# Kernel tuning notes

Measured on AMD Instinct MI355X. Metric: run time of the kernel, lower is better.

Reference implementation:

```python
"""Hybrid chunk-causal streaming encoder trunk (4 layers).

Inputs:  x (BATCH, SEQ, D_MODEL) float32 residual stream, c (BATCH, D_MODEL) float32
         conditioning vector, positions (BATCH, SEQ) int32 absolute frame indices,
         plus all learned parameters.
Output:  (BATCH, SEQ, D_MODEL).

Each layer: adaLN-modulated RMSNorm -> half-step SwiGLU FFN -> adaLN-modulated RMSNorm ->
token mixer -> adaLN-modulated RMSNorm -> half-step SwiGLU FFN.
Even layers: Conformer convolution module (A) and differential attention (B) as parallel head
groups sharing one combined input projection and one output projection.
Odd layers: multi-scale causal pooling mixer (C). Final RMSNorm.
"""
import jax, jax.numpy as jnp
from jax import lax
import numpy as np

D_MODEL = 1024
BATCH = 8
SEQ = 2048
DEPTH = 4

CHUNK = 64
Q_BLOCK = 128
N_EVEN = (DEPTH + 1) // 2
N_ODD = DEPTH // 2

CONV_CH = D_MODEL // 2
CONV_WIDTH = 31
DIFF_HEADS = 4
DIFF_HEAD_DIM = 64
DIFF_V_DIM = 2 * DIFF_HEAD_DIM
DIFF_WIDTH = DIFF_HEADS * DIFF_V_DIM
IN_COLS = 2 * CONV_CH + 3 * DIFF_WIDTH
MIX_WIDTH = CONV_CH + DIFF_WIDTH
ROPE_THETA = 500000.0
ROT_DIM = DIFF_HEAD_DIM // 4

POOL_WINDOWS = (2, 4, 8, 16)
POOL_GROUPS = len(POOL_WINDOWS)
POOL_GROUP_CH = D_MODEL // POOL_GROUPS

D_FF = 2816
N_SUB = 3
EPS = 1e-6


def rmsnorm(x, g, eps=EPS):
    xf = x.astype(jnp.float32)
    y = xf * lax.rsqrt(jnp.mean(xf * xf, axis=-1, keepdims=True) + eps)
    return (y * g.astype(jnp.float32)).astype(x.dtype)


def layernorm(x, g, b, eps=EPS):
    xf = x.astype(jnp.float32)
    mu = jnp.mean(xf, axis=-1, keepdims=True)
    var = jnp.mean(jnp.square(xf - mu), axis=-1, keepdims=True)
    y = (xf - mu) * lax.rsqrt(var + eps)
    return (y * g.astype(jnp.float32) + b.astype(jnp.float32)).astype(x.dtype)


def modulate(x, g, shift, scale):
    return rmsnorm(x, g) * (1.0 + scale[:, None, :]) + shift[:, None, :]


def swiglu(h, w1, w3, w2):
    return (jax.nn.silu(h @ w1) * (h @ w3)) @ w2


def rotary_tables(positions):
    inv_freq = ROPE_THETA ** (-jnp.arange(0, ROT_DIM, 2, dtype=jnp.float32) / ROT_DIM)
    ang = positions.astype(jnp.float32)[..., None] * inv_freq
    return jnp.cos(ang), jnp.sin(ang)


def partial_rotary(t, cos, sin):
    half = ROT_DIM // 2
    cos = cos[:, :, None, None, :].astype(t.dtype)
    sin = sin[:, :, None, None, :].astype(t.dtype)
    t1 = t[..., :half]
    t2 = t[..., half:ROT_DIM]
    return jnp.concatenate([t1 * cos - t2 * sin, t2 * cos + t1 * sin, t[..., ROT_DIM:]], axis=-1)


def diff_attention(q, k, v, lam):
    S = q.shape[1]
    scale = DIFF_HEAD_DIM ** -0.5
    outs = []
    for i in range(S // Q_BLOCK):
        q0 = i * Q_BLOCK
        kend = q0 + Q_BLOCK
        s = jnp.einsum('bqhcd,bkhcd->bhcqk', q[:, q0:kend], k[:, :kend],
                       preferred_element_type=jnp.float32) * scale
        q_chunk = jnp.arange(q0, kend) // CHUNK
        k_chunk = jnp.arange(kend) // CHUNK
        mask = q_chunk[:, None] >= k_chunk[None, :]
        p = jax.nn.softmax(jnp.where(mask, s, -jnp.inf), axis=-1)
        w = p[:, :, 0] - lam * p[:, :, 1]
        outs.append(jnp.einsum('bhqk,bkhe->bqhe', w.astype(v.dtype), v[:, :kend]))
    return jnp.concatenate(outs, axis=1)


def conv_diff_mixer(h, cos, sin, w_in, w_out, conv_w, conv_b, conv_ln_g, conv_ln_b,
                    diff_lambda, subln_g, lambda_init):
    B, S, _ = h.shape
    z = h @ w_in
    a_val, a_gate, q, k, v = jnp.split(
        z, [CONV_CH, 2 * CONV_CH, 2 * CONV_CH + DIFF_WIDTH, 2 * CONV_CH + 2 * DIFF_WIDTH], axis=-1)
    a = a_val * jax.nn.sigmoid(a_gate)
    a = lax.conv_general_dilated(a, conv_w[:, None, :], window_strides=(1,),
                                 padding=[(CONV_WIDTH - 1, 0)],
                                 dimension_numbers=('NWC', 'WIO', 'NWC'),
                                 feature_group_count=CONV_CH) + conv_b
    a = jax.nn.silu(layernorm(a, conv_ln_g, conv_ln_b))
    q = partial_rotary(q.reshape(B, S, DIFF_HEADS, 2, DIFF_HEAD_DIM), cos, sin)
    k = partial_rotary(k.reshape(B, S, DIFF_HEADS, 2, DIFF_HEAD_DIM), cos, sin)
    v = v.reshape(B, S, DIFF_HEADS, DIFF_V_DIM)
    dl = diff_lambda.astype(jnp.float32)
    lam = jnp.exp(jnp.sum(dl[0] * dl[1])) - jnp.exp(jnp.sum(dl[2] * dl[3])) + lambda_init
    o = diff_attention(q, k, v, lam)
    o = (rmsnorm(o, subln_g) * (1.0 - lambda_init)).reshape(B, S, DIFF_WIDTH)
    return jnp.concatenate([a, o], axis=-1) @ w_out


def multiscale_pool(h, pool_w, pool_scale):
    B, S, D = h.shape
    hf = h.astype(jnp.float32)
    cs = lax.cumsum(hf, axis=1)
    count_base = jnp.arange(1, S + 1, dtype=jnp.float32)
    outs = []
    for g, win in enumerate(POOL_WINDOWS):
        lo, hi = g * POOL_GROUP_CH, (g + 1) * POOL_GROUP_CH
        cg = cs[..., lo:hi]
        lag = jnp.pad(cg[:, :S - win], ((0, 0), (win, 0), (0, 0)))
        mean = (cg - lag) / jnp.minimum(count_base, win)[None, :, None]
        outs.append((mean - hf[..., lo:hi]).astype(h.dtype))
    p = jnp.stack(outs, axis=2)
    y = jnp.einsum('bsgc,gce->bsge', p, pool_w).reshape(B, S, D)
    return y * pool_scale


def setup_inputs(seed: int = 0) -> dict:
    key = jax.random.key(seed)
    ks = jax.random.split(key, 24)
    f32 = jnp.float32
    nrm = lambda k, shape, s: jax.random.normal(k, shape, f32) * s
    x = jax.random.normal(ks[0], (BATCH, SEQ, D_MODEL), f32)
    c = jax.random.normal(ks[1], (BATCH, D_MODEL), f32)
    offset = jax.random.randint(ks[2], (BATCH, 1), 0, 64, dtype=jnp.int32) * CHUNK
    positions = offset + jnp.arange(SEQ, dtype=jnp.int32)[None, :]
    return {
        "x": x,
        "c": c,
        "positions": positions,
        "w_ada": nrm(ks[3], (DEPTH, D_MODEL, N_SUB * 3 * D_MODEL), 0.5 * D_MODEL ** -0.5),
        "b_ada": nrm(ks[4], (DEPTH, N_SUB * 3 * D_MODEL), 0.01),
        "norm_g": 1.0 + nrm(ks[5], (DEPTH, N_SUB, D_MODEL), 0.02),
        "ffn_w1": nrm(ks[6], (DEPTH, 2, D_MODEL, D_FF), D_MODEL ** -0.5),
        "ffn_w3": nrm(ks[7], (DEPTH, 2, D_MODEL, D_FF), D_MODEL ** -0.5),
        "ffn_w2": nrm(ks[8], (DEPTH, 2, D_FF, D_MODEL), D_FF ** -0.5),
        "w_in": nrm(ks[9], (N_EVEN, D_MODEL, IN_COLS), D_MODEL ** -0.5),
        "w_out": nrm(ks[10], (N_EVEN, MIX_WIDTH, D_MODEL), MIX_WIDTH ** -0.5),
        "conv_w": nrm(ks[11], (N_EVEN, CONV_WIDTH, CONV_CH), CONV_WIDTH ** -0.5),
        "conv_b": nrm(ks[12], (N_EVEN, CONV_CH), 0.01),
        "conv_ln_g": 1.0 + nrm(ks[13], (N_EVEN, CONV_CH), 0.02),
        "conv_ln_b": nrm(ks[14], (N_EVEN, CONV_CH), 0.01),
        "diff_lambda": nrm(ks[15], (N_EVEN, 4, DIFF_HEAD_DIM), 0.1),
        "subln_g": 1.0 + nrm(ks[16], (N_EVEN, DIFF_V_DIM), 0.02),
        "pool_w": nrm(ks[17], (N_ODD, POOL_GROUPS, POOL_GROUP_CH, POOL_GROUP_CH), POOL_GROUP_CH ** -0.5),
        "pool_scale": 1.0 + nrm(ks[18], (N_ODD, D_MODEL), 0.1),
        "final_g": 1.0 + nrm(ks[19], (D_MODEL,), 0.02),
    }


def reference(x, c, positions, w_ada, b_ada, norm_g, ffn_w1, ffn_w3, ffn_w2, w_in, w_out,
              conv_w, conv_b, conv_ln_g, conv_ln_b, diff_lambda, subln_g, pool_w, pool_scale,
              final_g):
    B = x.shape[0]
    cos, sin = rotary_tables(positions)
    cond = jax.nn.silu(c)
    for l in range(DEPTH):
        mod = (cond @ w_ada[l] + b_ada[l]).reshape(B, N_SUB, 3, D_MODEL)
        shift, scale, gate = mod[:, :, 0], mod[:, :, 1], mod[:, :, 2]
        h = modulate(x, norm_g[l, 0], shift[:, 0], scale[:, 0])
        x = x + 0.5 * gate[:, 0, None, :] * swiglu(h, ffn_w1[l, 0], ffn_w3[l, 0], ffn_w2[l, 0])
        h = modulate(x, norm_g[l, 1], shift[:, 1], scale[:, 1])
        if l % 2 == 0:
            e = l // 2
            lambda_init = 0.8 - 0.6 * float(np.exp(-0.3 * l))
            y = conv_diff_mixer(h, cos, sin, w_in[e], w_out[e], conv_w[e], conv_b[e],
                                conv_ln_g[e], conv_ln_b[e], diff_lambda[e], subln_g[e],
                                lambda_init)
        else:
            o = l // 2
            y = multiscale_pool(h, pool_w[o], pool_scale[o])
        x = x + gate[:, 1, None, :] * y
        h = modulate(x, norm_g[l, 2], shift[:, 2], scale[:, 2])
        x = x + 0.5 * gate[:, 2, None, :] * swiglu(h, ffn_w1[l, 1], ffn_w3[l, 1], ffn_w2[l, 1])
    return rmsnorm(x, final_g)
```

## Files before the change

kernel.hip:

```cpp
#include <hip/hip_runtime.h>
#include <hip/hip_cooperative_groups.h>
#include <cstdio>
#include <cstdint>
namespace cg = cooperative_groups;

#define LAS __attribute__((address_space(3)))
typedef unsigned short bf16_t;
typedef short bf16x8 __attribute__((ext_vector_type(8)));
typedef short s16x4 __attribute__((ext_vector_type(4)));
typedef float f32x4 __attribute__((ext_vector_type(4)));
typedef float f32x2 __attribute__((ext_vector_type(2)));
typedef unsigned u32x4 __attribute__((ext_vector_type(4)));
typedef unsigned u32x2 __attribute__((ext_vector_type(2)));

constexpr int NB = 8, SEQ = 2048, DM = 1024, MTOK = NB * SEQ, FF = 2816, DEPTH = 4;
constexpr int ADA_N = 9216;
constexpr int IN_COLS = 2560;
constexpr float EPS = 1e-6f;
constexpr float QSCALE = 0.18033688f;

constexpr size_t MiB = 1u << 20;
constexpr size_t WS_MOD = 1 * MiB;
constexpr size_t WS_ROT = 3 * MiB;
constexpr size_t WS_WPOOL = 4 * MiB;
// ... 362 lines not shown
            titem_store(ra, ta, scr, lane);
            if (two) titem_store(rb, tb, scr, lane);
        }
    }
}

__device__ __forceinline__ void norm_phase(const float* x, const float* g, const float* shift, const float* scale, bf16_t* H, int wave, int lane, int G, int bid) {
    const int gw = bid * 8 + wave, NGW = G * 8;
    for (int rb = gw; rb < MTOK / 8; rb += NGW) {
        const int row0 = rb * 8, b = row0 / SEQ;
        f32x4 gs[4], sh[4];
#pragma unroll
        for (int j = 0; j < 4; ++j) { const int c = 4 * lane + 256 * j; gs[j] = *(const f32x4*)(g + c) * (*(const f32x4*)(scale + (size_t)b * ADA_N + c) + 1.0f); sh[j] = *(const f32x4*)(shift + (size_t)b * ADA_N + c); }
        for (int rr = 0; rr < 8; ++rr) {
            const float* xr = x + (size_t)(row0 + rr) * DM + 4 * lane;
            f32x4 v[4]; float ss = 0.f;
#pragma unroll
            for (int j = 0; j < 4; ++j) { v[j] = *(const f32x4*)(xr + 256 * j); ss += (v[j][0] * v[j][0] + v[j][1] * v[j][1]) + (v[j][2] * v[j][2] + v[j][3] * v[j][3]); }
            const float rstd = 1.0f / sqrtf(wave_sum(ss) * (1.0f / DM) + EPS);
            bf16_t* hr = H + (size_t)(row0 + rr) * DM + 4 * lane;
#pragma unroll
            for (int j = 0; j < 4; ++j) { const f32x4 o = v[j] * rstd * gs[j] + sh[j]; u32x2 w; w.x = cvt_pk_bf16(o[0], o[1]); w.y = cvt_pk_bf16(o[2], o[3]); __builtin_nontemporal_store(w, (u32x2*)(hr + 256 * j)); }
        }
    }
}
__device__ __forceinline__ void final_norm_phase(float* x, const float* g, int wave, int lane, int G) {
    const int gw = blockIdx.x * 8 + wave, NGW = G * 8;
    f32x4 gs[4];
#pragma unroll
    for (int j = 0; j < 4; ++j) gs[j] = *(const f32x4*)(g + 4 * lane + 256 * j);
    for (int row = gw; row < MTOK; row += NGW) {
        float* xr = x + (size_t)row * DM + 4 * lane;
        f32x4 v[4]; float ss = 0.f;
#pragma unroll
        for (int j = 0; j < 4; ++j) { v[j] = *(const f32x4*)(xr + 256 * j); ss += (v[j][0] * v[j][0] + v[j][1] * v[j][1]) + (v[j][2] * v[j][2] + v[j][3] * v[j][3]); }
        const float rstd = 1.0f / sqrtf(wave_sum(ss) * (1.0f / DM) + EPS);
#pragma unroll
        for (int j = 0; j < 4; ++j) *(f32x4*)(xr + 256 * j) = v[j] * rstd * gs[j];
    }
}
__device__ __forceinline__ void normpool_phase(const float* x, const float* g, const float* shift, const float* scale, bf16_t* P, LAS unsigned char* lds, int tid, int wave, int lane, int G, int bid) {
    LAS float* hbuf = (LAS float*)lds;
    for (int tile = bid; tile < NB * 128; tile += G) {
        const int b = tile >> 7, t0 = (tile & 127) * 16;
        f32x4 gs[4], sh[4];
#pragma unroll
        for (int j = 0; j < 4; ++j) { const int c = 4 * lane + 256 * j; gs[j] = *(const f32x4*)(g + c) * (*(const f32x4*)(scale + (size_t)b * ADA_N + c) + 1.0f); sh[j] = *(const f32x4*)(shift + (size_t)b * ADA_N + c); }
        {
            f32x4 v[4][4];
#pragma unroll
            for (int q = 0; q < 4; ++q) { const int r = wave + 8 * q, s = t0 - 15 + r; const bool valid = (r < 31) && (s >= 0);
                const float* xr = x + (size_t)(b * SEQ + (valid ? s : 0)) * DM + 4 * lane;
#pragma unroll
                for (int j = 0; j < 4; ++j) v[q][j] = valid ? *(const f32x4*)(xr + 256 * j) : (f32x4){0.f, 0.f, 0.f, 0.f}; }
#pragma unroll
            for (int q = 0; q < 4; ++q) { const int r = wave + 8 * q, s = t0 - 15 + r;
                if (r < 31) {
                    float ss = 0.f;
#pragma unroll
                    for (int j = 0; j < 4; ++j) ss += (v[q][j][0] * v[q][j][0] + v[q][j][1] * v[q][j][1]) + (v[q][j][2] * v[q][j][2] + v[q][j][3] * v[q][j][3]);
                    const float rstd = 1.0f / sqrtf(wave_sum(ss) * (1.0f / DM) + EPS);
                    LAS float* hr = hbuf + r * 1024 + 4 * lane;
#pragma unroll
                    for (int j = 0; j < 4; ++j) *(LAS f32x4*)(hr + 256 * j) = (s >= 0) ? (f32x4)(v[q][j] * rstd * gs[j] + sh[j]) : (f32x4){0.f, 0.f, 0.f, 0.f};
                } }
        }
        __syncthreads();
        {
            const int cg = tid & 127, q4 = tid >> 7;
            const int win = 2 << (cg >> 5);
            const LAS f32x4* hb = (const LAS f32x4*)hbuf + 2 * cg;
            const int r0 = 15 + 4 * q4;
            f32x4 s0 = {0.f, 0.f, 0.f, 0.f}, s1 = s0;
            for (int j = 1; j < win; ++j) { s0 += hb[(r0 - j) * 256]; s1 += hb[(r0 - j) * 256 + 1]; }
#pragma unroll
            for (int k = 0; k < 4; ++k) {
                const int r = r0 + k, s = t0 + 4 * q4 + k;
                const f32x4 h0 = hb[r * 256], h1 = hb[r * 256 + 1];
                s0 += h0; s1 += h1;
                const int cnt = (s + 1 < win) ? (s + 1) : win;
                const float inv = 1.0f / (float)cnt;
                const f32x4 p0 = s0 * inv - h0, p1 = s1 * inv - h1;
                u32x4 o; o.x = cvt_pk_bf16(p0[0], p0[1]); o.y = cvt_pk_bf16(p0[2], p0[3]); o.z = cvt_pk_bf16(p1[0], p1[1]); o.w = cvt_pk_bf16(p1[2], p1[3]);
                *(u32x4*)(P + (size_t)(b * SEQ + s) * DM + 8 * cg) = o;
                s0 -= hb[(r - win + 1) * 256]; s1 -= hb[(r - win + 1) * 256 + 1];
            }
        }
        __syncthreads();
    }
}

__device__ __forceinline__ void attn_unit(LAS unsigned char* lds, int b, int hh, int jp, const bf16_t* Q, const bf16_t* Kg, const bf16_t* Vt, bf16_t* MIX,
                                          float lam, float oscale, const float* subg, int tid, int wave, int lane) {
    constexpr int KSTR = 136, VSTR = 72;
    constexpr int KBUF = 64 * KSTR * 2, VBUF = 128 * VSTR * 2;
    constexpr int OFF_K = 0, OFF_V = 2 * KBUF, OFF_X = 0, XS = 132;
    const int c = wave & 1, rg = wave >> 1, l15 = lane & 15, fq = lane >> 4;
    const size_t tok0 = (size_t)b * SEQ;
    const int s0 = jp * 128, nt = 2 * jp + 2, my_last = (rg < 2) ? 2 * jp : 2 * jp + 1;
    bf16x8 yq[2][2];
#pragma unroll
    for (int g = 0; g < 2; ++g) { const bf16_t* qp = Q + (tok0 + s0 + rg * 32 + g * 16 + l15) * 512 + hh * 128 + c * 64 + fq * 8; yq[g][0] = *(const bf16x8*)qp; yq[g][1] = *(const bf16x8*)(qp + 32); }
    const bf16_t* kg0 = Kg + (tok0 + (tid >> 4)) * 512 + hh * 128 + (tid & 15) * 8;
    const bf16_t* vg0 = Vt + (size_t)(hh * 128 + (tid >> 3)) * MTOK + tok0 + (tid & 7) * 8;
    const int kl = ((tid >> 4) * KSTR + (tid & 15) * 8) * 2, vl = ((tid >> 3) * VSTR + (tid & 7) * 8) * 2;
    u32x4 rk0, rk1, rv0, rv1;
    rk0 = *(const u32x4*)kg0; rk1 = *(const u32x4*)(kg0 + 32 * 512); rv0 = *(const u32x4*)vg0; rv1 = *(const u32x4*)(vg0 + (size_t)64 * MTOK);
    *(LAS u32x4*)(lds + OFF_K + kl) = rk0; *(LAS u32x4*)(lds + OFF_K + kl + 32 * KSTR * 2) = rk1;
    *(LAS u32x4*)(lds + OFF_V + vl) = rv0; *(LAS u32x4*)(lds + OFF_V + vl + 64 * VSTR * 2) = rv1;
    __syncthreads();
    float mrow[2] = {-1e30f, -1e30f}, lrow[2] = {0.f, 0.f};
    f32x4 ot[2][8];
#pragma unroll
    for (int g = 0; g < 2; ++g)
#pragma unroll
        for (int eb = 0; eb < 8; ++eb) ot[g][eb] = (f32x4){0.f, 0.f, 0.f, 0.f};
    const int kfo = (l15 * KSTR + c * 64 + fq * 8) * 2;
    const int vfo = (l15 * VSTR + 4 * fq) * 2;
    for (int kt = 0; kt < nt; ++kt) {
        const int cur = kt & 1;
        if (kt + 1 < nt) { const bf16_t* kg = kg0 + (size_t)(kt + 1) * 64 * 512; const bf16_t* vg = vg0 + (kt + 1) * 64;
            rk0 = *(const u32x4*)kg; rk1 = *(const u32x4*)(kg + 32 * 512); rv0 = *(const u32x4*)vg; rv1 = *(const u32x4*)(vg + (size_t)64 * MTOK); }
        if (kt <= my_last) {
            const LAS unsigned char* Kc = lds + OFF_K + cur * KBUF + kfo;
            const LAS unsigned char* Vc = lds + OFF_V + cur * VBUF + vfo;
            f32x4 st[2][4];
#pragma unroll
            for (int t = 0; t < 4; ++t) {
                const bf16x8 k0 = *(const LAS bf16x8*)(Kc + t * 16 * KSTR * 2), k1 = *(const LAS bf16x8*)(Kc + t * 16 * KSTR * 2 + 64);
#pragma unroll
                for (int g = 0; g < 2; ++g) {
                    st[g][t] = __builtin_amdgcn_mfma_f32_16x16x32_bf16(k0, yq[g][0], (f32x4){0.f, 0.f, 0.f, 0.f}, 0, 0, 0);
                    st[g][t] = __builtin_amdgcn_mfma_f32_16x16x32_bf16(k1, yq[g][1], st[g][t], 0, 0, 0); }
            }
            bf16x8 py[2][2];
#pragma unroll
            for (int g = 0; g < 2; ++g) {
                float mx = st[g][0][0];
#pragma unroll
                for (int t = 0; t < 4; ++t)
#pragma unroll
                    for (int i = 0; i < 4; ++i) mx = fmaxf(mx, st[g][t][i]);
                mx = fmaxf(mx, xor_lane<16>(mx)); mx = half_max(mx);
                const float mn = fmaxf(mrow[g], mx), alpha = fast_exp2(mrow[g] - mn); mrow[g] = mn;
                float ls = 0.f;
#pragma unroll
                for (int t = 0; t < 4; ++t)
#pragma unroll
                    for (int i = 0; i < 4; ++i) { st[g][t][i] = fast_exp2(st[g][t][i] - mn); ls += st[g][t][i]; }
                lrow[g] = lrow[g] * alpha + ls;
#pragma unroll
                for (int eb = 0; eb < 8; ++eb) ot[g][eb] = ot[g][eb] * alpha;
                u32x4 pw0, pw1;
                pw0.x = cvt_pk_bf16(st[g][0][0], st[g][0][1]); pw0.y = cvt_pk_bf16(st[g][0][2], st[g][0][3]); pw0.z = cvt_pk_bf16(st[g][1][0], st[g][1][1]); pw0.w = cvt_pk_bf16(st[g][1][2], st[g][1][3]);
                pw1.x = cvt_pk_bf16(st[g][2][0], st[g][2][1]); pw1.y = cvt_pk_bf16(st[g][2][2], st[g][2][3]); pw1.z = cvt_pk_bf16(st[g][3][0], st[g][3][1]); pw1.w = cvt_pk_bf16(st[g][3][2], st[g][3][3]);
                py[g][0] = __builtin_bit_cast(bf16x8, pw0); py[g][1] = __builtin_bit_cast(bf16x8, pw1);
            }
#pragma unroll
            for (int eb = 0; eb < 8; ++eb) {
                const LAS unsigned char* vp = Vc + eb * 16 * VSTR * 2;
                const s16x4 a0 = *(const LAS s16x4*)(vp), a1 = *(const LAS s16x4*)(vp + 32), a2 = *(const LAS s16x4*)(vp + 64), a3 = *(const LAS s16x4*)(vp + 96);
                const bf16x8 v0 = (bf16x8){a0[0], a0[1], a0[2], a0[3], a1[0], a1[1], a1[2], a1[3]};
                const bf16x8 v1 = (bf16x8){a2[0], a2[1], a2[2], a2[3], a3[0], a3[1], a3[2], a3[3]};
#pragma unroll
                for (int g = 0; g < 2; ++g) {
                    ot[g][eb] = __builtin_amdgcn_mfma_f32_16x16x32_bf16(v0, py[g][0], ot[g][eb], 0, 0, 0);
                    ot[g][eb] = __builtin_amdgcn_mfma_f32_16x16x32_bf16(v1, py[g][1], ot[g][eb], 0, 0, 0); }
            }
        }
        if (kt + 1 < nt) { const int nb = cur ^ 1;
            *(LAS u32x4*)(lds + OFF_K + nb * KBUF + kl) = rk0; *(LAS u32x4*)(lds + OFF_K + nb * KBUF + kl + 32 * KSTR * 2) = rk1;
            *(LAS u32x4*)(lds + OFF_V + nb * VBUF + vl) = rv0; *(LAS u32x4*)(lds + OFF_V + nb * VBUF + vl + 64 * VSTR * 2) = rv1; }
        __syncthreads();
    }
#pragma unroll
    for (int g = 0; g < 2; ++g) {
        float l = lrow[g]; l += xor_lane<16>(l); l = half_sum(l);
        const float linv = 1.0f / l;
        LAS float* xr = (LAS float*)(lds + OFF_X) + (rg * 32 + g * 16 + l15) * XS + 4 * fq;
        if (c == 1) {
#pragma unroll
            for (int eb = 0; eb < 8; ++eb) *(LAS f32x4*)(xr + 16 * eb) = ot[g][eb] * linv;
        } else {
#pragma unroll
            for (int eb = 0; eb < 8; ++eb) ot[g][eb] = ot[g][eb] * linv;
        }
    }
    __syncthreads();
    if (c == 0) {
#pragma unroll
        for (int g = 0; g < 2; ++g) {
            const LAS float* xr = (const LAS float*)(lds + OFF_X) + (rg * 32 + g * 16 + l15) * XS + 4 * fq;
            float ss = 0.f;
#pragma unroll
            for (int eb = 0; eb < 8; ++eb) { const f32x4 o1 = *(const LAS f32x4*)(xr + 16 * eb); const f32x4 o = ot[g][eb] - o1 * lam; ot[g][eb] = o; ss += (o[0] * o[0] + o[1] * o[1]) + (o[2] * o[2] + o[3] * o[3]); }
            ss += xor_lane<16>(ss); ss = half_sum(ss);
            const float rstd = oscale / sqrtf(ss * (1.0f / 128.0f) + EPS);
            bf16_t* op = MIX + (tok0 + s0 + rg * 32 + g * 16 + l15) * DM + 512 + hh * 128 + 4 * fq;
#pragma unroll
            for (int eb = 0; eb < 8; ++eb) { const f32x4 gg = *(const f32x4*)(subg + 16 * eb + 4 * fq); const f32x4 o = ot[g][eb] * rstd * gg;
                u32x2 w; w.x = cvt_pk_bf16(o[0], o[1]); w.y = cvt_pk_bf16(o[2], o[3]); *(u32x2*)(op + 16 * eb) = w; }
        }
    }
    __syncthreads();
}

__device__ __forceinline__ void conv_tile(LAS unsigned char* lds, int b, int t0, const bf16_t* Ab, const float* cw, const float* cb, const float* lng, const float* lnb, bf16_t* MIX, int tid, int wave, int lane) {
    LAS bf16_t* ain = (LAS bf16_t*)lds;
    LAS float* cout = (LAS float*)(lds + 63488);
    for (int pidx = tid; pidx < 62 * 64; pidx += 512) { const int r = pidx >> 6, cp = (pidx & 63) * 8, s = t0 - 30 + r;
        u32x4 v = (u32x4){0u, 0u, 0u, 0u};
        if (s >= 0) v = *(const u32x4*)(Ab + (size_t)(b * SEQ + s) * 512 + cp);
        *(LAS u32x4*)(ain + r * 512 + cp) = v; }
    const int chp = (tid & 255) * 2, th = tid >> 8;
    float w0[31], w1[31];
#pragma unroll
    for (int j = 0; j < 31; ++j) { const f32x2 wv = *(const f32x2*)(cw + j * 512 + chp); w0[j] = wv[0]; w1[j] = wv[1]; }
    const f32x2 bias = *(const f32x2*)(cb + chp);
    __syncthreads();
#pragma unroll 1
    for (int q = 0; q < 16; ++q) { const int tt = th * 16 + q;
        const LAS unsigned* ap = (const LAS unsigned*)(ain + tt * 512 + chp);
        float a0 = bias[0], a1 = bias[1];
#pragma unroll
        for (int j = 0; j < 31; ++j) { const unsigned v = ap[j * 256]; a0 += w0[j] * __builtin_bit_cast(float, v << 16); a1 += w1[j] * __builtin_bit_cast(float, v & 0xffff0000u); }
        *(LAS f32x2*)(cout + tt * 512 + chp) = (f32x2){a0, a1}; }
    __syncthreads();
    {
        const f32x4 g0 = *(const f32x4*)(lng + 8 * lane), g1 = *(const f32x4*)(lng + 8 * lane + 4), b0 = *(const f32x4*)(lnb + 8 * lane), b1 = *(const f32x4*)(lnb + 8 * lane + 4);
#pragma unroll
        for (int q = 0; q < 4; ++q) { const int tt = wave * 4 + q;
            f32x4 v0 = *(const LAS f32x4*)(cout + tt * 512 + 8 * lane), v1 = *(const LAS f32x4*)(cout + tt * 512 + 8 * lane + 4);
            const float mu = wave_sum((v0[0] + v0[1]) + (v0[2] + v0[3]) + (v1[0] + v1[1]) + (v1[2] + v1[3])) * (1.0f / 512.0f);
            v0 = v0 - mu; v1 = v1 - mu;
            const float var = wave_sum((v0[0] * v0[0] + v0[1] * v0[1]) + (v0[2] * v0[2] + v0[3] * v0[3]) + (v1[0] * v1[0] + v1[1] * v1[1]) + (v1[2] * v1[2] + v1[3] * v1[3])) * (1.0f / 512.0f);
            const float rstd = 1.0f / sqrtf(var + EPS);
            v0 = v0 * rstd * g0 + b0; v1 = v1 * rstd * g1 + b1;
#pragma unroll
            for (int i = 0; i < 4; ++i) { v0[i] = siluf_fast(v0[i]); v1[i] = siluf_fast(v1[i]); }
            u32x4 o; o.x = cvt_pk_bf16(v0[0], v0[1]); o.y = cvt_pk_bf16(v0[2], v0[3]); o.z = cvt_pk_bf16(v1[0], v1[1]); o.w = cvt_pk_bf16(v1[2], v1[3]);
            *(u32x4*)(MIX + (size_t)(b * SEQ + t0 + tt) * DM + 8 * lane) = o; }
    }
    __syncthreads();
}


#define XB_TMO      128
#define XB_XCNT(j)  (256  + 64 * (j))
#define XB_XSUB(j)  (1280 + 64 * (j))
#define XB_XGEN(j)  (2304 + 64 * (j))
#define XB_TOP      3328
#define XB_TOPGEN   3392
#define XB_SPIN_CAP (1u << 18)
constexpr int XB_LDS_OFF = 131072 + 64;
__device__ __forceinline__ unsigned xb_ld(unsigned* p)              { return __hip_atomic_load(p, __ATOMIC_RELAXED, __HIP_MEMORY_SCOPE_AGENT); }
__device__ __forceinline__ unsigned xb_add(unsigned* p, unsigned v) { return __hip_atomic_fetch_add(p, v, __ATOMIC_RELAXED, __HIP_MEMORY_SCOPE_AGENT); }
__device__ __forceinline__ unsigned xb_xcc_id() { return (unsigned)__builtin_amdgcn_s_getreg((3 << 11) | 20) & 0xFu; }
#define XB_SPIN(cond, bar) do { unsigned _sp = 0; while (cond) { __builtin_amdgcn_s_sleep(1); \
    if ((++_sp & 255u) == 0u) { if (xb_ld(&(bar)[XB_TMO])) break; if (_sp > XB_SPIN_CAP) { atomicAdd(&(bar)[XB_TMO], 1u); break; } } } } while (0)
__device__ __forceinline__ void xcd_barrier_complete(unsigned* bar, unsigned x, unsigned& nloc, unsigned& nx) {
    const unsigned G = gridDim.x * gridDim.y * gridDim.z;
    unsigned sum, cnt, mine, sp = 0u;
    for (;;) {
        sum = 0u; cnt = 0u; mine = 0u;
#pragma unroll
        for (unsigned j = 0; j < 16; ++j) { const unsigned c = xb_ld(&bar[XB_XCNT(j)]); sum += c; cnt += (c > 0u) ? 1u : 0u; mine = (j == x) ? c : mine; }
        if (sum == G) break;
        __builtin_amdgcn_s_sleep(1);
        if ((++sp & 255u) == 0u) { if (xb_ld(&bar[XB_TMO])) break; if (sp > XB_SPIN_CAP) { atomicAdd(&bar[XB_TMO], 1u); break; } }
    }
    nloc = mine > 0u ? mine : 1u; nx = cnt > 0u ? cnt : 1u;
}
__device__ __forceinline__ void xcd_barrier(unsigned* bar, LAS unsigned char* lds, int tid) {
    asm volatile("s_waitcnt vmcnt(0)" ::: "memory");
    __syncthreads();
    if (tid == 0) {
        volatile LAS unsigned* st = (volatile LAS unsigned*)(lds + XB_LDS_OFF);
        const unsigned x = xb_xcc_id();
        __builtin_amdgcn_s_waitcnt(0);
        unsigned nloc = st[0], nx = st[1];
        if (nloc == 0u) { xcd_barrier_complete(bar, x, nloc, nx); st[0] = nloc; st[1] = nx; }
        const unsigned old = xb_add(&bar[XB_XSUB(x)], 1u);
        const unsigned gen = old / nloc;
        if (old + 1u == (gen + 1u) * nloc) {
            __builtin_amdgcn_fence(__ATOMIC_RELEASE, "agent");
            asm volatile("s_waitcnt vmcnt(0)" ::: "memory");
            const unsigned og = xb_add(&bar[XB_TOP], 1u);
            const unsigned tg = og / nx;
            if (og + 1u == (tg + 1u) * nx) xb_add(&bar[XB_TOPGEN], 1u);
            else XB_SPIN(xb_ld(&bar[XB_TOPGEN]) == tg, bar);
            __builtin_amdgcn_fence(__ATOMIC_ACQUIRE, "agent");
            xb_add(&bar[XB_XGEN(x)], 1u);
            asm volatile("s_waitcnt vmcnt(0)" ::: "memory");
        } else {
            XB_SPIN(xb_ld(&bar[XB_XGEN(x)]) == gen, bar);
            __builtin_amdgcn_fence(__ATOMIC_ACQUIRE, "agent");
            asm volatile("s_waitcnt vmcnt(0)" ::: "memory");
        }
    }
    __syncthreads();
}

typedef const __attribute__((address_space(4))) Params* ParamsK;
template <int PH>
__device__ __forceinline__ void run_phase(LAS unsigned char* lds, const int wave_s) {
    constexpr int KIND_T[18] = {0, 1, 2, 0, 3, 4, 2, 0, 1, 2, 0, 1, 2, 5, 2, 0, 1, 2};
    constexpr int SUB_T[18] = {0, 0, 0, 1, 1, 1, 1, 2, 2, 2, 0, 0, 0, 1, 1, 2, 2, 2};
    constexpr int pr = PH / 18, st = PH % 18, kind = KIND_T[st], sub = SUB_T[st], l = 2 * pr + (st >= 10 ? 1 : 0);
    int tid; { int z_; asm volatile("s_mov_b32 %0, 0" : "=s"(z_)); int l_ = __builtin_amdgcn_mbcnt_hi(~0u, __builtin_amdgcn_mbcnt_lo(~0u, (unsigned)z_)); int w_ = wave_s; asm volatile("" : "+v"(l_), "+s"(w_)); tid = w_ * 64 + l_; }
    int bid = blockIdx.x, G = gridDim.x; asm volatile("" : "+s"(bid), "+s"(G));
    int zoff = 0; asm volatile("s_mov_b32 %0, 0" : "=s"(zoff)); zoff = __builtin_amdgcn_readfirstlane(zoff);
    ParamsK pp = (ParamsK)((const __attribute__((address_space(4))) char*)__builtin_amdgcn_kernarg_segment_ptr() + zoff);
    unsigned char* ws = pp->ws;
    const float* xs = (PH < 3) ? (const float*)pp->in[0] : (const float*)pp->out;
    const float* mbase = (const float*)(ws + WS_MOD) + (size_t)l * NB * ADA_N + sub * 3 * DM;
    const float* ng = (const float*)pp->in[5] + (size_t)(l * 3 + sub) * DM;
    bf16_t* H = (bf16_t*)(ws + WS_H);
    const int lane = tid & 63, wave = __builtin_amdgcn_readfirstlane(tid >> 6);
    if constexpr (kind == 0) {
        norm_phase(xs, ng, mbase, mbase + DM, H, wave, lane, G, bid);
    } else if constexpr (kind == 1) {
        constexpr int lf = l * 2 + (sub >> 1);
        pg8::GemmC g1{H, (const bf16_t*)(ws + WS_W13) + (size_t)lf * 5632 * DM};
        pg8::StaticOrder S; S.init(MTOK, 5632, G, bid);
        pg8::EpiSwiGLU E{(bf16_t*)(ws + WS_U), FF};
        pg8::gemm_phase<pg8::EpiSwiGLU, DM, DM, DM, 0, false>(lds, g1, S, E, tid);
        if constexpr (lf < 7) {
            if (G == 256 && bid >= 128)
                convert_ffn((const float*)pp->in[6], (const float*)pp->in[7], (const float*)pp->in[8], ws, lf + 1, (LAS float*)(lds + wave * 8448), (bid - 128) * 8 + wave, 128 * 8, lane);
        }
    } else if constexpr (kind == 2) {
        pg8::EpiRMW e2;
        e2.xin = xs; e2.xout = pp->out; e2.gate = mbase + 2 * DM; e2.cscale = nullptr; e2.coef = 1.0f;
        pg8::StaticOrder S; S.init(MTOK, DM, G, bid);
        if constexpr (sub != 1) { constexpr int lf = l * 2 + (sub >> 1); e2.coef = 0.5f;
            pg8::GemmC g2{(const bf16_t*)(ws + WS_U), (const bf16_t*)(ws + WS_W2) + (size_t)lf * DM * FF};
            pg8::gemm_phase<pg8::EpiRMW, FF, FF, FF, 0>(lds, g2, S, e2, tid); }
        else if constexpr ((l & 1) == 0) { pg8::GemmC g2{(const bf16_t*)(ws + WS_MIX), (const bf16_t*)(ws + WS_WOUT) + (size_t)(l >> 1) * DM * DM};
            pg8::gemm_phase<pg8::EpiRMW, DM, DM, DM, 0>(lds, g2, S, e2, tid); }
        else { pg8::GemmC g2{H, (const bf16_t*)(ws + WS_WPOOL) + (size_t)(l >> 1) * DM * 256}; e2.cscale = (const float*)pp->in[18] + (size_t)(l >> 1) * DM;
            pg8::gemm_phase<pg8::EpiRMW, 256, DM, 256, 256>(lds, g2, S, e2, tid); }
    } else if constexpr (kind == 3) {
        constexpr int e = l >> 1;
        { pg8::GemmC gi{H, (const bf16_t*)(ws + WS_WIN) + (size_t)e * IN_COLS * DM};
          pg8::StaticOrder S; S.init(MTOK, 2048, G, bid);
          pg8::EpiIn E{(bf16_t*)(ws + WS_A), (bf16_t*)(ws + WS_Q), (bf16_t*)(ws + WS_K), (const float*)(ws + WS_ROT)};
          pg8::gemm_phase<pg8::EpiIn, DM, DM, DM, 0>(lds, gi, S, E, tid); }
        { pg8::GemmC gv{(const bf16_t*)(ws + WS_WIN) + (size_t)e * IN_COLS * DM + (size_t)2048 * DM, H};
          pg8::StaticOrder S; S.init(512, MTOK, G, bid);
          pg8::EpiPlain E{(bf16_t*)(ws + WS_VT), MTOK};
          pg8::gemm_phase<pg8::EpiPlain, DM, DM, DM, 0>(lds, gv, S, E, tid); }
    } else if constexpr (kind == 4) {
        constexpr int e = l >> 1;
        constexpr float linit = (l == 0) ? 0.2f : 0.47071302f;
        const float* dl = (const float*)pp->in[15] + (size_t)e * 256;
        const float d01 = wave_sum(dl[lane] * dl[64 + lane]), d23 = wave_sum(dl[128 + lane] * dl[192 + lane]);
        const float lam = expf(d01) - expf(d23) + linit;
        const float* subg = (const float*)pp->in[16] + (size_t)e * 128;
        bf16_t* MIX = (bf16_t*)(ws + WS_MIX);
        for (int pi = bid; pi < 256; pi += G) {
            const int bh = pi >> 3, j = pi & 7;
            attn_unit(lds, bh >> 2, bh & 3, 15 - j, (const bf16_t*)(ws + WS_Q), (const bf16_t*)(ws + WS_K), (const bf16_t*)(ws + WS_VT), MIX, lam, 1.0f - linit, subg, tid, wave, lane);
            attn_unit(lds, bh >> 2, bh & 3, j, (const bf16_t*)(ws + WS_Q), (const bf16_t*)(ws + WS_K), (const bf16_t*)(ws + WS_VT), MIX, lam, 1.0f - linit, subg, tid, wave, lane);
        }
        __syncthreads();
        for (int ti = bid; ti < NB * 64; ti += G)
            conv_tile(lds, ti >> 6, (ti & 63) * 32, (const bf16_t*)(ws + WS_A), (const float*)pp->in[11] + (size_t)e * 31 * 512, (const float*)pp->in[12] + (size_t)e * 512,
                      (const float*)pp->in[13] + (size_t)e * 512, (const float*)pp->in[14] + (size_t)e * 512, MIX, tid, wave, lane);
    } else {
        normpool_phase(xs, ng, mbase, mbase + DM, H, lds, tid, wave, lane, G, bid);
    }
}

__global__ void __launch_bounds__(512) fwd_megakernel(Params p) {
    extern __shared__ __attribute__((aligned(16))) unsigned char lds_raw[];
    cg::grid_group grid = cg::this_grid();
    LAS unsigned char* lds = (LAS unsigned char*)lds_raw;
    if (threadIdx.x < 2) ((LAS unsigned*)(lds + XB_LDS_OFF))[threadIdx.x] = 0u;
    if (threadIdx.x == 0) (void)xb_add((unsigned*)p.ws + XB_XCNT(xb_xcc_id()), 1u);
    __syncthreads();
    const int wave_s = __builtin_amdgcn_readfirstlane(threadIdx.x >> 6);
    { const int tid = threadIdx.x, lane = tid & 63, wave = __builtin_amdgcn_readfirstlane(tid >> 6);
      prologue(p, lds, tid, wave, lane, (int)gridDim.x); }
#define GRID_SYNC() do { asm volatile("s_waitcnt vmcnt(0) lgkmcnt(0)" ::: "memory"); grid.sync(); \
                         __builtin_amdgcn_fence(__ATOMIC_ACQUIRE, "agent"); asm volatile("s_waitcnt vmcnt(0)" ::: "memory"); } while (0)
    GRID_SYNC();
#define XSYNC() do { int z_; asm volatile("s_mov_b32 %0, 0" : "=s"(z_)); z_ = __builtin_amdgcn_readfirstlane(z_); \
        ParamsK pq_ = (ParamsK)((const __attribute__((address_space(4))) char*)__builtin_amdgcn_kernarg_segment_ptr() + z_); \
        int l_ = __builtin_amdgcn_mbcnt_hi(~0u, __builtin_amdgcn_mbcnt_lo(~0u, (unsigned)z_)); int w_ = wave_s; asm volatile("" : "+v"(l_), "+s"(w_)); \
        xcd_barrier((unsigned*)pq_->ws, lds, w_ * 64 + l_); } while (0)
#define RUN(PH) run_phase<PH>(lds, wave_s); XSYNC();
    RUN(0) RUN(1) RUN(2) RUN(3) RUN(4) RUN(5) RUN(6) RUN(7) RUN(8) RUN(9) RUN(10) RUN(11) RUN(12) RUN(13) RUN(14) RUN(15) RUN(16) RUN(17)
    RUN(18) RUN(19) RUN(20) RUN(21) RUN(22) RUN(23) RUN(24) RUN(25) RUN(26) RUN(27) RUN(28) RUN(29) RUN(30) RUN(31) RUN(32) RUN(33) RUN(34) RUN(35)
#undef RUN
    { int tid; { int z_; asm volatile("s_mov_b32 %0, 0" : "=s"(z_)); int l_ = __builtin_amdgcn_mbcnt_hi(~0u, __builtin_amdgcn_mbcnt_lo(~0u, (unsigned)z_)); int w_ = wave_s; asm volatile("" : "+v"(l_), "+s"(w_)); tid = w_ * 64 + l_; }
      const int lane = tid & 63, wave = __builtin_amdgcn_readfirstlane(tid >> 6);
      int zoff = 0; asm volatile("s_mov_b32 %0, 0" : "=s"(zoff)); zoff = __builtin_amdgcn_readfirstlane(zoff);
      ParamsK pp = (ParamsK)((const __attribute__((address_space(4))) char*)__builtin_amdgcn_kernarg_segment_ptr() + zoff);
      final_norm_phase(pp->out, (const float*)pp->in[19], wave, lane, (int)gridDim.x); }
}

extern "C" void kernel_launch(void* const* d_in, const int* in_sizes, int n_in, void* d_out, int out_size, void* d_ws, size_t ws_size, hipStream_t stream) {
    static int grid = 0;
    if (grid == 0) {
        if (n_in != 20 || out_size != MTOK * DM || ws_size < WS_END) { fprintf(stderr, "kernel_launch: unexpected shapes (n_in %d out %d ws %zu)\n", n_in, out_size, ws_size); grid = -1; return; }
        int dev = 0, cus = 0, per_cu = 0;
        (void)hipGetDevice(&dev); (void)hipDeviceGetAttribute(&cus, hipDeviceAttributeMultiprocessorCount, dev);
        if (hipFuncSetAttribute((const void*)fwd_megakernel, hipFuncAttributeMaxDynamicSharedMemorySize, LDS_BYTES) != hipSuccess) { fprintf(stderr, "kernel_launch: hipFuncSetAttribute failed\n"); grid = -1; return; }
        if (hipOccupancyMaxActiveBlocksPerMultiprocessor(&per_cu, (const void*)fwd_megakernel, 512, LDS_BYTES) != hipSuccess || per_cu < 1) { fprintf(stderr, "kernel_launch: occupancy query says %d\n", per_cu); per_cu = 1; }
        (void)hipGetLastError();
        grid = cus * per_cu;
    }
    if (grid < 0) return;
    if (hipMemsetAsync(d_ws, 0, 1u << 20, stream) != hipSuccess) { fprintf(stderr, "kernel_launch: memset failed\n"); return; }
    Params p{};
    for (int i = 0; i < 20; ++i) p.in[i] = d_in[i];
    p.out = (float*)d_out; p.ws = (unsigned char*)d_ws;
    void* args[] = {&p};
    hipError_t e = hipLaunchCooperativeKernel((const void*)fwd_megakernel, dim3(grid), dim3(512), args, LDS_BYTES, stream);
    if (e != hipSuccess) fprintf(stderr, "cooperative launch failed: %s (grid %d)\n", hipGetErrorString(e), grid);
}
```

Before: 3.081 ms.

## Use XCD-local barriers at seams where work is XCD-partitioned

```diff
diff --git a/kernel.hip b/kernel.hip
--- a/kernel.hip
+++ b/kernel.hip
@@ -688,8 +688,29 @@
 }
 
 typedef const __attribute__((address_space(4))) Params* ParamsK;
+__device__ __forceinline__ void xcd_barrier_local(unsigned* bar, LAS unsigned char* lds, int tid) {
+    asm volatile("s_waitcnt vmcnt(0)" ::: "memory");
+    __syncthreads();
+    if (tid == 0) {
+        volatile LAS unsigned* st = (volatile LAS unsigned*)(lds + XB_LDS_OFF);
+        const unsigned x = xb_xcc_id();
+        __builtin_amdgcn_s_waitcnt(0);
+        const unsigned nloc = st[0];
+        const unsigned old = xb_add(&bar[XB_XSUB(x)], 1u);
+        const unsigned gen = old / nloc;
+        if (old + 1u == (gen + 1u) * nloc) xb_add(&bar[XB_XGEN(x)], 1u);
+        else XB_SPIN(xb_ld(&bar[XB_XGEN(x)]) == gen, bar);
+        __builtin_amdgcn_fence(__ATOMIC_ACQUIRE, "agent");
+        asm volatile("s_waitcnt vmcnt(0)" ::: "memory");
+    }
+    __syncthreads();
+}
+constexpr int PH_KIND[18] = {0, 1, 2, 0, 3, 4, 2, 0, 1, 2, 0, 1, 2, 5, 2, 0, 1, 2};
+constexpr bool local_seam(int ph) { return PH_KIND[ph % 18] == 1 || (ph < 35 && PH_KIND[ph % 18] == 0 && PH_KIND[(ph + 1) % 18] == 1); }
+#define XCD_UNIFORM(rank_s) (((volatile LAS unsigned*)(lds + XB_LDS_OFF))[4] == 1u && (rank_s) < 32)
+
 template <int PH>
-__device__ __forceinline__ void run_phase(LAS unsigned char* lds, const int wave_s) {
+__device__ __forceinline__ void run_phase(LAS unsigned char* lds, const int wave_s, const int xcd_s, const int rank_s) {
     constexpr int KIND_T[18] = {0, 1, 2, 0, 3, 4, 2, 0, 1, 2, 0, 1, 2, 5, 2, 0, 1, 2};
     constexpr int SUB_T[18] = {0, 0, 0, 1, 1, 1, 1, 2, 2, 2, 0, 0, 0, 1, 1, 2, 2, 2};
     constexpr int pr = PH / 18, st = PH % 18, kind = KIND_T[st], sub = SUB_T[st], l = 2 * pr + (st >= 10 ? 1 : 0);
@@ -703,22 +724,25 @@
     const float* ng = (const float*)pp->in[5] + (size_t)(l * 3 + sub) * DM;
     bf16_t* H = (bf16_t*)(ws + WS_H);
     const int lane = tid & 63, wave = __builtin_amdgcn_readfirstlane(tid >> 6);
+    const bool uni = XCD_UNIFORM(rank_s);
+    int cid = uni ? rank_s * 8 + xcd_s : bid, lin = uni ? xcd_s * 32 + rank_s : bid;
+    asm volatile("" : "+s"(cid), "+s"(lin));
     if constexpr (kind == 0) {
-        norm_phase(xs, ng, mbase, mbase + DM, H, wave, lane, G, bid);
+        norm_phase(xs, ng, mbase, mbase + DM, H, wave, lane, G, lin);
     } else if constexpr (kind == 1) {
         constexpr int lf = l * 2 + (sub >> 1);
         pg8::GemmC g1{H, (const bf16_t*)(ws + WS_W13) + (size_t)lf * 5632 * DM};
-        pg8::StaticOrder S; S.init(MTOK, 5632, G, bid);
+        pg8::StaticOrder S; S.init(MTOK, 5632, G, cid);
         pg8::EpiSwiGLU E{(bf16_t*)(ws + WS_U), FF};
         pg8::gemm_phase<pg8::EpiSwiGLU, DM, DM, DM, 0, false>(lds, g1, S, E, tid);
         if constexpr (lf < 7) {
-            if (G == 256 && bid >= 128)
-                convert_ffn((const float*)pp->in[6], (const float*)pp->in[7], (const float*)pp->in[8], ws, lf + 1, (LAS float*)(lds + wave * 8448), (bid - 128) * 8 + wave, 128 * 8, lane);
+            if (G == 256 && cid >= 128)
+                convert_ffn((const float*)pp->in[6], (const float*)pp->in[7], (const float*)pp->in[8], ws, lf + 1, (LAS float*)(lds + wave * 8448), (cid - 128) * 8 + wave, 128 * 8, lane);
         }
     } else if constexpr (kind == 2) {
         pg8::EpiRMW e2;
         e2.xin = xs; e2.xout = pp->out; e2.gate = mbase + 2 * DM; e2.cscale = nullptr; e2.coef = 1.0f;
-        pg8::StaticOrder S; S.init(MTOK, DM, G, bid);
+        pg8::StaticOrder S; S.init(MTOK, DM, G, cid);
         if constexpr (sub != 1) { constexpr int lf = l * 2 + (sub >> 1); e2.coef = 0.5f;
             pg8::GemmC g2{(const bf16_t*)(ws + WS_U), (const bf16_t*)(ws + WS_W2) + (size_t)lf * DM * FF};
             pg8::gemm_phase<pg8::EpiRMW, FF, FF, FF, 0>(lds, g2, S, e2, tid); }
@@ -729,11 +753,11 @@
     } else if constexpr (kind == 3) {
         constexpr int e = l >> 1;
         { pg8::GemmC gi{H, (const bf16_t*)(ws + WS_WIN) + (size_t)e * IN_COLS * DM};
-          pg8::StaticOrder S; S.init(MTOK, 2048, G, bid);
+          pg8::StaticOrder S; S.init(MTOK, 2048, G, cid);
           pg8::EpiIn E{(bf16_t*)(ws + WS_A), (bf16_t*)(ws + WS_Q), (bf16_t*)(ws + WS_K), (const float*)(ws + WS_ROT)};
           pg8::gemm_phase<pg8::EpiIn, DM, DM, DM, 0>(lds, gi, S, E, tid); }
         { pg8::GemmC gv{(const bf16_t*)(ws + WS_WIN) + (size_t)e * IN_COLS * DM + (size_t)2048 * DM, H};
-          pg8::StaticOrder S; S.init(512, MTOK, G, bid);
+          pg8::StaticOrder S; S.init(512, MTOK, G, cid);
           pg8::EpiPlain E{(bf16_t*)(ws + WS_VT), MTOK};
           pg8::gemm_phase<pg8::EpiPlain, DM, DM, DM, 0>(lds, gv, S, E, tid); }
     } else if constexpr (kind == 4) {
@@ -763,19 +787,31 @@
     cg::grid_group grid = cg::this_grid();
     LAS unsigned char* lds = (LAS unsigned char*)lds_raw;
     if (threadIdx.x < 2) ((LAS unsigned*)(lds + XB_LDS_OFF))[threadIdx.x] = 0u;
-    if (threadIdx.x == 0) (void)xb_add((unsigned*)p.ws + XB_XCNT(xb_xcc_id()), 1u);
-    __syncthreads();
+    if (threadIdx.x == 0) { const unsigned x_ = xb_xcc_id(); const unsigned r_ = xb_add((unsigned*)p.ws + XB_XCNT(x_), 1u);
+        ((LAS unsigned*)(lds + XB_LDS_OFF))[2] = x_; ((LAS unsigned*)(lds + XB_LDS_OFF))[3] = r_; }
+    __syncthreads();
+    const int xcd_s = __builtin_amdgcn_readfirstlane((int)((volatile LAS unsigned*)(lds + XB_LDS_OFF))[2]), rank_s = __builtin_amdgcn_readfirstlane((int)((volatile LAS unsigned*)(lds + XB_LDS_OFF))[3]);
     const int wave_s = __builtin_amdgcn_readfirstlane(threadIdx.x >> 6);
     { const int tid = threadIdx.x, lane = tid & 63, wave = __builtin_amdgcn_readfirstlane(tid >> 6);
       prologue(p, lds, tid, wave, lane, (int)gridDim.x); }
 #define GRID_SYNC() do { asm volatile("s_waitcnt vmcnt(0) lgkmcnt(0)" ::: "memory"); grid.sync(); \
                          __builtin_amdgcn_fence(__ATOMIC_ACQUIRE, "agent"); asm volatile("s_waitcnt vmcnt(0)" ::: "memory"); } while (0)
     GRID_SYNC();
+    if (threadIdx.x == 0) { unsigned nloc_, nx_; xcd_barrier_complete((unsigned*)p.ws, (unsigned)xcd_s, nloc_, nx_);
+        ((volatile LAS unsigned*)(lds + XB_LDS_OFF))[0] = nloc_; ((volatile LAS unsigned*)(lds + XB_LDS_OFF))[1] = nx_;
+        unsigned n32_ = 0u;
+        for (unsigned j = 0; j < 16; ++j) n32_ += (xb_ld((unsigned*)p.ws + XB_XCNT(j)) == 32u) ? 1u : 0u;
+        ((volatile LAS unsigned*)(lds + XB_LDS_OFF))[4] = (n32_ == 8u && nx_ == 8u && gridDim.x == 256u) ? 1u : 0u; }
+    __syncthreads();
 #define XSYNC() do { int z_; asm volatile("s_mov_b32 %0, 0" : "=s"(z_)); z_ = __builtin_amdgcn_readfirstlane(z_); \
         ParamsK pq_ = (ParamsK)((const __attribute__((address_space(4))) char*)__builtin_amdgcn_kernarg_segment_ptr() + z_); \
         int l_ = __builtin_amdgcn_mbcnt_hi(~0u, __builtin_amdgcn_mbcnt_lo(~0u, (unsigned)z_)); int w_ = wave_s; asm volatile("" : "+v"(l_), "+s"(w_)); \
         xcd_barrier((unsigned*)pq_->ws, lds, w_ * 64 + l_); } while (0)
-#define RUN(PH) run_phase<PH>(lds, wave_s); XSYNC();
+#define XSYNC_L() do { int z_; asm volatile("s_mov_b32 %0, 0" : "=s"(z_)); z_ = __builtin_amdgcn_readfirstlane(z_); \
+        ParamsK pq_ = (ParamsK)((const __attribute__((address_space(4))) char*)__builtin_amdgcn_kernarg_segment_ptr() + z_); \
+        int l_ = __builtin_amdgcn_mbcnt_hi(~0u, __builtin_amdgcn_mbcnt_lo(~0u, (unsigned)z_)); int w_ = wave_s; asm volatile("" : "+v"(l_), "+s"(w_)); \
+        if (XCD_UNIFORM(rank_s)) xcd_barrier_local((unsigned*)pq_->ws, lds, w_ * 64 + l_); else xcd_barrier((unsigned*)pq_->ws, lds, w_ * 64 + l_); } while (0)
+#define RUN(PH) run_phase<PH>(lds, wave_s, xcd_s, rank_s); if constexpr (local_seam(PH)) XSYNC_L(); else XSYNC();
     RUN(0) RUN(1) RUN(2) RUN(3) RUN(4) RUN(5) RUN(6) RUN(7) RUN(8) RUN(9) RUN(10) RUN(11) RUN(12) RUN(13) RUN(14) RUN(15) RUN(16) RUN(17)
     RUN(18) RUN(19) RUN(20) RUN(21) RUN(22) RUN(23) RUN(24) RUN(25) RUN(26) RUN(27) RUN(28) RUN(29) RUN(30) RUN(31) RUN(32) RUN(33) RUN(34) RUN(35)
 #undef RUN
```

Result: no change. 3.033 ms (-1.5%).
